# Performance work log

Measured on AMD Instinct MI355X. Metric: run time of the kernel, lower is better.

## Reference

```python
"""Hybrid parallel-branch decoder block (Griffin-style gated merge) with two causal token mixers.

Each layer does the following.
  xn = RMSNorm(x)
  One combined input projection of xn is split column-wise into: the MLA query latent, the MLA KV latent,
  the MLA decoupled rotary key, the differential-attention q/k/v, and the two branch gate pre-activations.
  Branch A is multi-head latent attention (DeepSeek-V3 style): low-rank q / kv latents, each RMSNormed and
  up-projected, plus a decoupled rotary key shared by all heads.
  Branch B is differential attention: (softmax(q1 k1^T) - lambda * softmax(q2 k2^T)) V, followed by a per-head
  RMSNorm and a (1 - lambda_init) scale. Partial rotary is applied to the first quarter of each head dim.
  Each branch is projected to D_MODEL, gated by sigmoid(xn W_g + b) per channel, summed, then passed through
  one output projection and added to the residual.
  A pre-RMSNorm dense SwiGLU FFN follows with a residual add.
After the last layer a final RMSNorm is applied.

Inputs: x (BATCH, SEQ, D_MODEL) float32; positions (BATCH, SEQ) int32; per-layer weights stacked on a
leading DEPTH axis. Output: (BATCH, SEQ, D_MODEL).
"""
import math
import jax, jax.numpy as jnp
from jax import lax
import numpy as np

D_MODEL = 1024
BATCH = 2
SEQ = 8192
DEPTH = 1

ROPE_THETA = 500000.0
NORM_EPS = 1e-6
BLOCK_Q = 128
MLA_HEADS = 8
MLA_NOPE_DIM = 64
MLA_ROPE_DIM = 32
MLA_QK_DIM = MLA_NOPE_DIM + MLA_ROPE_DIM
MLA_V_DIM = 64
MLA_Q_RANK = 384
MLA_KV_RANK = 256
MLA_WIDTH = MLA_HEADS * MLA_V_DIM
DIFF_HEADS = 4
DIFF_HEAD_DIM = 64
DIFF_V_DIM = 2 * DIFF_HEAD_DIM
DIFF_ROT_DIM = DIFF_HEAD_DIM // 4
DIFF_QK_WIDTH = DIFF_HEADS * 2 * DIFF_HEAD_DIM
DIFF_WIDTH = DIFF_HEADS * DIFF_V_DIM
N_BRANCHES = 2
IN_SIZES = (MLA_Q_RANK, MLA_KV_RANK, MLA_ROPE_DIM, DIFF_QK_WIDTH, DIFF_QK_WIDTH, DIFF_WIDTH, N_BRANCHES * D_MODEL)
IN_WIDTH = MLA_Q_RANK + MLA_KV_RANK + MLA_ROPE_DIM + 2 * DIFF_QK_WIDTH + DIFF_WIDTH + N_BRANCHES * D_MODEL
FFN_HIDDEN = ((-(-8 * D_MODEL // 3) + 255) // 256) * 256


def rmsnorm(x, g):
    xf = x.astype(jnp.float32)
    y = xf * lax.rsqrt(jnp.mean(xf * xf, axis=-1, keepdims=True) + NORM_EPS)
    return (y * g.astype(jnp.float32)).astype(x.dtype)


def apply_rope(x, positions, rot_dim):
    """Rotate-half rotary on the first rot_dim dims of x [B, S, ..., D]; positions [B, S]."""
    half = rot_dim // 2
    inv_freq = jnp.exp(-math.log(ROPE_THETA) * jnp.arange(half, dtype=jnp.float32) * (2.0 / rot_dim))
    ang = positions.astype(jnp.float32)[..., None] * inv_freq
    ang = ang.reshape(ang.shape[:2] + (1,) * (x.ndim - 3) + (half,))
    cos, sin = jnp.cos(ang), jnp.sin(ang)
    xr = x[..., :rot_dim].astype(jnp.float32)
    x1, x2 = xr[..., :half], xr[..., half:]
    rot = jnp.concatenate([x1 * cos - x2 * sin, x2 * cos + x1 * sin], axis=-1).astype(x.dtype)
    return jnp.concatenate([rot, x[..., rot_dim:]], axis=-1)


def causal_attention(q, k, v):
    """Causal softmax attention swept over 128-query blocks. q,k [B,S,H,Dk], v [B,S,H,Dv] -> [B,S,H,Dv]."""
    B, S, H, Dk = q.shape
    Dv = v.shape[-1]
    nb = S // BLOCK_Q
    scale = Dk ** -0.5
    qb = q.reshape(B, nb, BLOCK_Q, H, Dk).transpose(1, 0, 2, 3, 4)
    kpos = jnp.arange(S)

    def one_block(args):
        qi, i = args
        s = jnp.einsum('bqhd,bkhd->bhqk', qi, k).astype(jnp.float32) * scale
        qpos = i * BLOCK_Q + jnp.arange(BLOCK_Q)
        s = jnp.where(kpos[None, :] <= qpos[:, None], s, -jnp.inf)
        p = jax.nn.softmax(s, axis=-1).astype(v.dtype)
        return jnp.einsum('bhqk,bkhd->bqhd', p, v)

    out = lax.map(one_block, (qb, jnp.arange(nb)))
    return out.transpose(1, 0, 2, 3, 4).reshape(B, S, H, Dv)


def setup_inputs(seed: int = 0) -> dict:
    key = jax.random.key(seed)
    ks = jax.random.split(key, 24)

    def dense(k, fan_in, fan_out):
        return jax.random.normal(k, (DEPTH, fan_in, fan_out), jnp.float32) * fan_in ** -0.5

    def gain(k, n):
        return 1.0 + 0.02 * jax.random.normal(k, (DEPTH, n), jnp.float32)

    def small(k, n, s):
        return s * jax.random.normal(k, (DEPTH, n), jnp.float32)

    x = jax.random.normal(ks[0], (BATCH, SEQ, D_MODEL), jnp.float32)
    positions = jnp.broadcast_to(jnp.arange(SEQ, dtype=jnp.int32)[None, :], (BATCH, SEQ))
    return {
        "x": x,
        "positions": positions,
        "norm_mix_g": gain(ks[1], D_MODEL),
        "w_in": dense(ks[2], D_MODEL, IN_WIDTH),
        "b_gate": small(ks[3], N_BRANCHES * D_MODEL, 0.1),
        "mla_q_norm_g": gain(ks[4], MLA_Q_RANK),
        "mla_w_uq": dense(ks[5], MLA_Q_RANK, MLA_HEADS * MLA_QK_DIM),
        "mla_kv_norm_g": gain(ks[6], MLA_KV_RANK),
        "mla_w_ukv": dense(ks[7], MLA_KV_RANK, MLA_HEADS * (MLA_NOPE_DIM + MLA_V_DIM)),
        "diff_lambda_q1": small(ks[8], DIFF_HEAD_DIM, 0.1),
        "diff_lambda_k1": small(ks[9], DIFF_HEAD_DIM, 0.1),
        "diff_lambda_q2": small(ks[10], DIFF_HEAD_DIM, 0.1),
        "diff_lambda_k2": small(ks[11], DIFF_HEAD_DIM, 0.1),
        "diff_subln_g": gain(ks[12], DIFF_V_DIM),
        "w_branch_mla": dense(ks[13], MLA_WIDTH, D_MODEL),
        "w_branch_diff": dense(ks[14], DIFF_WIDTH, D_MODEL),
        "w_out": dense(ks[15], D_MODEL, D_MODEL),
        "norm_ffn_g": gain(ks[16], D_MODEL),
        "w_ffn_gate": dense(ks[17], D_MODEL, FFN_HIDDEN),
        "w_ffn_up": dense(ks[18], D_MODEL, FFN_HIDDEN),
        "w_ffn_down": dense(ks[19], FFN_HIDDEN, D_MODEL),
        "norm_final_g": 1.0 + 0.02 * jax.random.normal(ks[20], (D_MODEL,), jnp.float32),
    }


def reference(x, positions, norm_mix_g, w_in, b_gate, mla_q_norm_g, mla_w_uq, mla_kv_norm_g, mla_w_ukv,
              diff_lambda_q1, diff_lambda_k1, diff_lambda_q2, diff_lambda_k2, diff_subln_g,
              w_branch_mla, w_branch_diff, w_out, norm_ffn_g, w_ffn_gate, w_ffn_up, w_ffn_down, norm_final_g):
    B, S, _ = x.shape
    split_idx = [int(v) for v in np.cumsum(IN_SIZES)[:-1]]
    for l in range(DEPTH):
        xn = rmsnorm(x, norm_mix_g[l])
        proj = jnp.einsum('bsd,de->bse', xn, w_in[l])
        q_lat, kv_lat, k_rope, dq, dk, dv, gate_pre = jnp.split(proj, split_idx, axis=-1)

        q = jnp.einsum('bsr,re->bse', rmsnorm(q_lat, mla_q_norm_g[l]), mla_w_uq[l])
        q = q.reshape(B, S, MLA_HEADS, MLA_QK_DIM)
        q_nope, q_pe = q[..., :MLA_NOPE_DIM], apply_rope(q[..., MLA_NOPE_DIM:], positions, MLA_ROPE_DIM)
        kv = jnp.einsum('bsr,re->bse', rmsnorm(kv_lat, mla_kv_norm_g[l]), mla_w_ukv[l])
        kv = kv.reshape(B, S, MLA_HEADS, MLA_NOPE_DIM + MLA_V_DIM)
        k_nope, v_mla = kv[..., :MLA_NOPE_DIM], kv[..., MLA_NOPE_DIM:]
        k_pe = apply_rope(k_rope[:, :, None, :], positions, MLA_ROPE_DIM)
        q_mla = jnp.concatenate([q_nope, q_pe], axis=-1)
        k_mla = jnp.concatenate([k_nope, jnp.broadcast_to(k_pe, (B, S, MLA_HEADS, MLA_ROPE_DIM))], axis=-1)
        o_mla = causal_attention(q_mla, k_mla, v_mla).reshape(B, S, MLA_WIDTH)

        dq = apply_rope(dq.reshape(B, S, DIFF_HEADS, 2, DIFF_HEAD_DIM), positions, DIFF_ROT_DIM)
        dk = apply_rope(dk.reshape(B, S, DIFF_HEADS, 2, DIFF_HEAD_DIM), positions, DIFF_ROT_DIM)
        dv = dv.reshape(B, S, DIFF_HEADS, DIFF_V_DIM)
        o1 = causal_attention(dq[..., 0, :], dk[..., 0, :], dv)
        o2 = causal_attention(dq[..., 1, :], dk[..., 1, :], dv)
        lambda_init = 0.8 - 0.6 * math.exp(-0.3 * l)
        lam = (jnp.exp(jnp.sum(diff_lambda_q1[l].astype(jnp.float32) * diff_lambda_k1[l].astype(jnp.float32)))
               - jnp.exp(jnp.sum(diff_lambda_q2[l].astype(jnp.float32) * diff_lambda_k2[l].astype(jnp.float32)))
               + lambda_init).astype(o1.dtype)
        o_diff = rmsnorm(o1 - lam * o2, diff_subln_g[l]) * (1.0 - lambda_init)
        o_diff = o_diff.reshape(B, S, DIFF_WIDTH)

        gates = jax.nn.sigmoid(gate_pre + b_gate[l])
        g_mla, g_diff = gates[..., :D_MODEL], gates[..., D_MODEL:]
        merged = (g_mla * jnp.einsum('bse,ed->bsd', o_mla, w_branch_mla[l])
                  + g_diff * jnp.einsum('bse,ed->bsd', o_diff, w_branch_diff[l]))
        x = x + jnp.einsum('bsd,de->bse', merged, w_out[l])

        hn = rmsnorm(x, norm_ffn_g[l])
        hid = jax.nn.silu(jnp.einsum('bsd,df->bsf', hn, w_ffn_gate[l])) * jnp.einsum('bsd,df->bsf', hn, w_ffn_up[l])
        x = x + jnp.einsum('bsf,fd->bsd', hid, w_ffn_down[l])
    return rmsnorm(x, norm_final_g)
```

## Files before the change

kernel.hip:

```cpp
#include <hip/hip_runtime.h>
#include <hip/hip_cooperative_groups.h>
#include <cstdio>
#include <cstdint>
namespace cg = cooperative_groups;
namespace pg8 {
#define PG8_LAS __attribute__((address_space(3)))
typedef unsigned short bf16_t;
typedef short bf16x8 __attribute__((ext_vector_type(8)));
typedef float f32x4 __attribute__((ext_vector_type(4)));
typedef unsigned u32x4 __attribute__((ext_vector_type(4)));
constexpr int BM = 256, BK = 64, HALF = 128, HTB = HALF * BK * 2  , STAGE_BYTES = 8 * HTB, NXCD = 8, WGM = 8;

__host__ __device__ __forceinline__ int lds_byte(int r, int c) { const int st = (r >> 4) * 2 + (c >> 5), rr = r & 15, cc = c & 31, ob = rr * 64 + cc * 2; return st * 1024 + (ob ^ (((ob >> 9) & 1) << 5)); }
__host__ __device__ __forceinline__ void stage_rc(int b, int& R, int& C) { const int st = b / 1024, sb = b % 1024, swz = sb ^ (((sb >> 9) & 1) << 5); R = (st >> 1) * 16 + swz / 64; C = (st & 1) * 32 + (swz % 64) / 2; }
__host__ __device__ __forceinline__ int perm32(int rho) { const int n = rho >> 4, i = rho & 15; return 8 * (i >> 2) + 4 * n + (i & 3); }

struct Unit { int pm, pn; };
struct Gemm { const bf16_t* A; const bf16_t* Bt; int M, N, K; };

struct StaticOrder {
    int nM, nN, nwg, G, c;
    __host__ __device__ void init(int M, int N, int G_, int c_) { nM = M / BM; nN = N / BM; nwg = nM * nN; G = G_; c = c_; }
    __host__ __device__ bool next(int i, Unit& u) const {
        const long L = (long)i * G + c; if (L >= nwg) return false;
        int wgid = (int)L; { const int q = nwg / NXCD, r = nwg % NXCD, xcd = wgid % NXCD, off = wgid / NXCD; wgid = (xcd < r ? xcd * (q + 1) : r * (q + 1) + (xcd - r) * q) + off; }
        const int nig = WGM * nN, gid = wgid / nig, fm = gid * WGM, gsz = (nM - fm) < WGM ? (nM - fm) : WGM;
        u.pm = fm + ((wgid % nig) % gsz); u.pn = (wgid % nig) / gsz; return true;
    }
    __device__ __forceinline__ void a_ready(const Unit&) const {}
    __device__ __forceinline__ void done(const Unit&) const {}
};

typedef float f32x2_t __attribute__((ext_vector_type(2))); typedef __bf16 bf16x2_t __attribute__((ext_vector_type(2)));
__device__ __forceinline__ unsigned cvt_pk_bf16(float lo, float hi) { f32x2_t v = {lo, hi}; bf16x2_t b = __builtin_convertvector(v, bf16x2_t); return __builtin_bit_cast(unsigned, b); }
typedef float f32x2 __attribute__((ext_vector_type(2)));
template <class Epi, class Sched, bool ALIGN_EPI = false, bool SP2 = false>
__device__ __forceinline__ void gemm_phase(PG8_LAS unsigned char* lds, const Gemm g, const Sched& S, const Epi& E) {
    const int tid = threadIdx.x, wid = __builtin_amdgcn_readfirstlane(tid >> 6), lane = tid & 63, wr = wid >> 2, wc = wid & 3, fr = lane & 15, fq = lane >> 4;
    const int K = g.K, nt = K / BK;
    unsigned voffA[2], voffB[2];
#pragma unroll
    for (int i = 0; i < 2; ++i) { int R, C; stage_rc(tid * 16 + i * 8192, R, C); const int Rb = Epi::PERM ? ((R & ~31) + perm32(R & 31)) : R;
        voffA[i] = (unsigned)(R * K + C) * 2u; voffB[i] = (unsigned)(Rb * K + C) * 2u; }
    const size_t kstep = (size_t)(BK * 2);
    const size_t hstep = (size_t)HALF * K * 2;
    const size_t tstep = 2 * hstep;
    const unsigned ldsw = (unsigned)wid * 1024u;
    const int aoff = lds_byte(wr * 64 + fr, fq * 8), boff = lds_byte(wc * 32 + fr, fq * 8);
#define PG8_SA(b, h) (((b) * 2 + (h)) * HTB)
#define PG8_SB(b, h) ((4 + (b) * 2 + (h)) * HTB)
#define PG8_STAGE(bufoff, gbase, voff) do { _Pragma("unroll") for (int _i = 0; _i < 2; ++_i) \
        __builtin_amdgcn_global_load_lds((const unsigned*)((const char*)(gbase) + (voff)[_i]), (PG8_LAS unsigned*)(lds + (bufoff) + ldsw + _i * 8192), 16, 0, 0); } while (0)
#define PG8_LDA(dst, b, h) do { _Pragma("unroll") for (int m = 0; m < 4; ++m) _Pragma("unroll") for (int k = 0; k < 2; ++k) dst[m][k] = *(const PG8_LAS bf16x8*)(lds + PG8_SA(b, h) + aoff + m * 2048 + k * 1024); } while (0)
#define PG8_LDB(dst, b, h) do { _Pragma("unroll") for (int n = 0; n < 2; ++n) _Pragma("unroll") for (int k = 0; k < 2; ++k) dst[n][k] = *(const PG8_LAS bf16x8*)(lds + PG8_SB(b, h) + boff + n * 2048 + k * 1024); } while (0)
#define PG8_MMA(ai, bj, At, Bt) do { __builtin_amdgcn_s_setprio(1); _Pragma("unroll") for (int m = 0; m < 4; ++m) _Pragma("unroll") for (int n = 0; n < 2; ++n) _Pragma("unroll") for (int k = 0; k < 2; ++k) \
        acc[ai][bj][m][n] = __builtin_amdgcn_mfma_f32_16x16x32_bf16(Bt[n][k], At[m][k], acc[ai][bj][m][n], 0, 0, 0); __builtin_amdgcn_s_setprio(0); } while (0)
#define PG8_WAIT_V(n) asm volatile("s_waitcnt vmcnt(" #n ")" ::: "memory")
#define PG8_WAIT_L(n) asm volatile("s_waitcnt lgkmcnt(" #n ")" ::: "memory")
#define PG8_BAR __builtin_amdgcn_s_barrier()
#define PG8_SCHED __builtin_amdgcn_sched_barrier(0)
    Unit cur, nxt; int ui = 0;
    if (!S.next(0, cur)) return;
    f32x4 acc[2][2][4][2];
#pragma unroll
    for (int a = 0; a < 2; ++a)
#pragma unroll
        for (int b = 0; b < 2; ++b)
#pragma unroll
            for (int m = 0; m < 4; ++m)
#pragma unroll
                for (int n = 0; n < 2; ++n) acc[a][b][m][n] = (f32x4){0.f, 0.f, 0.f, 0.f};
    bf16x8 At[4][2], B0[2][2], B1[2][2];
    const char* cA = (const char*)g.A + (size_t)cur.pm * tstep; const char* cB = (const char*)g.Bt + (size_t)cur.pn * tstep;
    S.a_ready(cur);
    if constexpr (SP2) {
        PG8_STAGE(PG8_SB(0, 0), cB, voffB); PG8_STAGE(PG8_SB(0, 1), cB + hstep, voffB); PG8_STAGE(PG8_SA(0, 0), cA, voffA); PG8_STAGE(PG8_SA(0, 1), cA + hstep, voffA);
        if (wr == 1) PG8_BAR;
        PG8_WAIT_V(2); PG8_BAR;
        PG8_STAGE(PG8_SB(1, 0), cB + kstep, voffB); PG8_STAGE(PG8_SA(1, 0), cA + kstep, voffA); PG8_STAGE(PG8_SB(1, 1), cB + hstep + kstep, voffB);
        PG8_WAIT_V(6); PG8_BAR;
    } else {
        PG8_STAGE(PG8_SB(0, 0), cB, voffB); PG8_STAGE(PG8_SA(0, 0), cA, voffA); PG8_STAGE(PG8_SB(0, 1), cB + hstep, voffB); PG8_STAGE(PG8_SA(0, 1), cA + hstep, voffA);
        if (wr == 1) PG8_BAR;
        PG8_WAIT_V(4); PG8_BAR;
        PG8_STAGE(PG8_SB(1, 0), cB + kstep, voffB); PG8_STAGE(PG8_SA(1, 0), cA + kstep, voffA); PG8_STAGE(PG8_SB(1, 1), cB + hstep + kstep, voffB);
        PG8_WAIT_V(6); PG8_BAR;
    }
    for (;;) {
        const bool has_next = S.next(ui + 1, nxt);
        const char* nA = has_next ? (const char*)g.A + (size_t)nxt.pm * tstep : cA; const char* nB = has_next ? (const char*)g.Bt + (size_t)nxt.pn * tstep : cB;
#pragma unroll 1
        for (int t = 0; t < nt; t += 2) {
            const bool last = (t == nt - 2);
            const char* a1 = cA + (size_t)(t + 1) * kstep;
            const char* a2 = last ? nA : cA + (size_t)(t + 2) * kstep; const char* b2 = last ? nB : cB + (size_t)(t + 2) * kstep;
            const char* a3 = a2 + kstep; const char* b3 = b2 + kstep;
            if (last && has_next) S.a_ready(nxt);
            if constexpr (SP2) {
            PG8_LDB(B0, 0, 0); PG8_LDB(B1, 0, 1); PG8_SCHED; PG8_LDA(At, 0, 0); PG8_STAGE(PG8_SA(1, 1), a1 + hstep, voffA);
            PG8_WAIT_V(8); PG8_WAIT_L(0); PG8_BAR; PG8_MMA(0, 0, At, B0); PG8_MMA(0, 1, At, B1); PG8_BAR; PG8_SCHED;
            PG8_LDA(At, 0, 1); PG8_STAGE(PG8_SB(0, 0), b2, voffB); PG8_STAGE(PG8_SB(0, 1), b2 + hstep, voffB); PG8_STAGE(PG8_SA(0, 0), a2, voffA);
            PG8_WAIT_V(8); PG8_WAIT_L(0); PG8_BAR; PG8_MMA(1, 0, At, B0); PG8_MMA(1, 1, At, B1); PG8_BAR; PG8_SCHED;
            PG8_LDB(B0, 1, 0); PG8_LDB(B1, 1, 1); PG8_SCHED; PG8_LDA(At, 1, 0); PG8_STAGE(PG8_SA(0, 1), a2 + hstep, voffA);
            PG8_WAIT_V(8); PG8_WAIT_L(0); PG8_BAR; PG8_MMA(0, 0, At, B0); PG8_MMA(0, 1, At, B1); PG8_BAR; PG8_SCHED;
            PG8_LDA(At, 1, 1); PG8_STAGE(PG8_SB(1, 0), b3, voffB); PG8_STAGE(PG8_SB(1, 1), b3 + hstep, voffB); PG8_STAGE(PG8_SA(1, 0), a3, voffA);
            PG8_WAIT_V(8); PG8_WAIT_L(0); PG8_BAR; PG8_MMA(1, 0, At, B0); PG8_MMA(1, 1, At, B1); PG8_BAR; PG8_SCHED;
            } else {
            PG8_LDB(B0, 0, 0); PG8_SCHED; PG8_LDA(At, 0, 0); PG8_STAGE(PG8_SA(1, 1), a1 + hstep, voffA);
            PG8_WAIT_L(8); PG8_BAR; PG8_WAIT_L(0); PG8_MMA(0, 0, At, B0); PG8_BAR; PG8_SCHED;
            PG8_LDB(B1, 0, 1); PG8_STAGE(PG8_SB(0, 0), b2, voffB);
            PG8_BAR; PG8_WAIT_L(0); PG8_MMA(0, 1, At, B1); PG8_BAR;
            PG8_LDA(At, 0, 1); PG8_STAGE(PG8_SA(0, 0), a2, voffA);
            PG8_BAR; PG8_WAIT_L(0); PG8_MMA(1, 0, At, B0); PG8_BAR; PG8_SCHED;
            PG8_STAGE(PG8_SB(0, 1), b2 + hstep, voffB);
            PG8_WAIT_V(6); PG8_BAR; PG8_MMA(1, 1, At, B1); PG8_BAR;
            PG8_LDB(B0, 1, 0); PG8_SCHED; PG8_LDA(At, 1, 0); PG8_STAGE(PG8_SA(0, 1), a2 + hstep, voffA);
            PG8_WAIT_L(8); PG8_BAR; PG8_WAIT_L(0); PG8_MMA(0, 0, At, B0); PG8_BAR; PG8_SCHED;
            PG8_LDB(B1, 1, 1); PG8_STAGE(PG8_SB(1, 0), b3, voffB);
            PG8_BAR; PG8_WAIT_L(0); PG8_MMA(0, 1, At, B1); PG8_BAR;
            PG8_LDA(At, 1, 1); PG8_STAGE(PG8_SA(1, 0), a3, voffA);
            PG8_BAR; PG8_WAIT_L(0); PG8_MMA(1, 0, At, B0); PG8_BAR; PG8_SCHED;
// ... 247 lines not shown
                asm volatile("" ::: "memory");
            }
    }
};
template <int STEP> struct EpiBranch {
    static constexpr bool PERM = false, AFTER_DRAIN = false;
    const bf16* GATES; float* TMP; bf16* MERGED;
    __device__ __forceinline__ void operator()(const f32x4 (&acc)[2][2][4][2], const Unit& u, int wr, int wc, int fr, int fq) const {
        const int row0 = u.pm * 256 + wr * 64 + fr, col0 = u.pn * 256 + wc * 32 + 4 * fq;
#pragma unroll
        for (int ai = 0; ai < 2; ++ai)
#pragma unroll
            for (int m = 0; m < 4; ++m) {
                const int row = row0 + ai * 128 + m * 16;
#pragma unroll
                for (int bj = 0; bj < 2; ++bj)
#pragma unroll
                    for (int n = 0; n < 2; ++n) {
                        const int col = col0 + bj * 128 + n * 16;
                        const v2u gw = *(const v2u*)(GATES + (size_t)row * 2048 + STEP * 1024 + col);
                        const f32x4 g = {bf2f(gw.x & 0xffffu), bf2f(gw.x >> 16), bf2f(gw.y & 0xffffu), bf2f(gw.y >> 16)};
                        float* tp = TMP + (size_t)row * 1024 + col;
                        if (STEP == 0) *(f32x4*)tp = acc[ai][bj][m][n] * g;
                        else { const f32x4 t = *(const f32x4*)tp; *(v2u*)(MERGED + (size_t)row * 1024 + col) = pack4(t + acc[ai][bj][m][n] * g); }
                    }
            }
    }
};
struct EpiRes {
    static constexpr bool PERM = false, AFTER_DRAIN = false;
    const float* base; float* out; bf16* outb; float* ss;
    __device__ __forceinline__ void operator()(const f32x4 (&acc)[2][2][4][2], const Unit& u, int wr, int wc, int fr, int fq) const {
        const int row0 = u.pm * 256 + wr * 64 + fr, col0 = u.pn * 256 + wc * 32 + 4 * fq;
#pragma unroll
        for (int ai = 0; ai < 2; ++ai)
#pragma unroll
            for (int m = 0; m < 4; ++m) {
                const int row = row0 + ai * 128 + m * 16; float s = 0.f;
#pragma unroll
                for (int bj = 0; bj < 2; ++bj)
#pragma unroll
                    for (int n = 0; n < 2; ++n) {
                        const size_t off = (size_t)row * 1024 + col0 + bj * 128 + n * 16;
                        const f32x4 v = *(const f32x4*)(base + off) + acc[ai][bj][m][n];
                        s += (v[0] * v[0] + v[1] * v[1]) + (v[2] * v[2] + v[3] * v[3]);
                        *(f32x4*)(out + off) = v;
                        if (outb) *(v2u*)(outb + off) = pack4(v);
                    }
                s += __shfl_xor(s, 16); s += __shfl_xor(s, 32);
                if (fq == 0) ss[(size_t)row * 16 + u.pn * 4 + wc] = s;
            }
    }
};
struct EpiSwiglu {
    static constexpr bool PERM = true, AFTER_DRAIN = false;
    bf16* H; const float* ss1;
    __device__ __forceinline__ void operator()(const f32x4 (&acc)[2][2][4][2], const Unit& u, int wr, int wc, int fr, int fq) const {
        const int row0 = u.pm * 256 + wr * 64 + fr, col0 = u.pn * 128 + wc * 32 + 8 * fq;
#pragma unroll
        for (int ai = 0; ai < 2; ++ai)
#pragma unroll
            for (int m = 0; m < 4; ++m) {
                const int row = row0 + ai * 128 + m * 16;
                float sq = 0.f;
#pragma unroll
                for (int k = 0; k < 4; ++k) { const f32x4 p = *(const f32x4*)(ss1 + (size_t)row * 16 + 4 * k); sq += (p[0] + p[1]) + (p[2] + p[3]); }
                const float rs = rsqrtf(sq * (1.f / 1024.f) + EPS);
                f32x4 o[2];
#pragma unroll
                for (int n = 0; n < 2; ++n) {
                    const f32x4 g = acc[ai][0][m][n] * rs, up = acc[ai][1][m][n] * rs;
#pragma unroll
                    for (int j = 0; j < 4; ++j) o[n][j] = g[j] * sigmoidf_(g[j]) * up[j];
                }
                *(v4u*)(H + (size_t)row * FF + col0) = pack8(o[0], o[1]);
            }
    }
};

template <int DK, int DV>
__device__ __forceinline__ void attn_unit(LAS unsigned char* lds, const bf16* Qp, int ldq, const bf16* Kp, int ldk, const bf16* VTp, bf16* Op, int ldo, int qb) {
    constexpr int KC = DK / 8, KP = DK * 2 + 16, VP = 144, KTB = 64 * KP, BUF = KTB + DV * VP;
    constexpr int KCH = 64 * KC, VCH = DV * 8, NKL = (KCH + 511) / 512, NVL = VCH / 512, NDB = DV / 32, NQC = DK / 16;
    const int tid = threadIdx.x, lane = tid & 63, w = __builtin_amdgcn_readfirstlane(tid >> 6), q = lane & 31, hi = lane >> 5;
    const bool grpB = w >= 4;
    const int q0 = qb * 256, NT = 4 * (qb + 1);
    LAS bf16x8* qsp = (LAS bf16x8*)(lds + 3 * BUF + w * (NQC * 1024)) + lane;
    { const bf16* qrow = Qp + (size_t)(q0 + 32 * w + q) * ldq + 8 * hi;
#pragma unroll
      for (int c = 0; c < NQC; ++c) qsp[c * 64] = *(const bf16x8*)(qrow + 16 * c); }
    v4u kra[NKL], vra[NVL], krb[NKL], vrb[NVL];
#define ATT_LOAD(t, KR, VR) do { \
    _Pragma("unroll") for (int i_ = 0; i_ < NKL; ++i_) { int id_ = tid + 512 * i_; if ((KCH % 512 != 0) && id_ >= KCH) id_ -= 512; { const int r_ = id_ / KC, c_ = id_ % KC; KR[i_] = *(const v4u*)(Kp + (size_t)(64 * (t) + r_) * ldk + c_ * 8); } } \
    _Pragma("unroll") for (int i_ = 0; i_ < NVL; ++i_) { const int id_ = tid + 512 * i_; const int d_ = id_ >> 3, c_ = id_ & 7; VR[i_] = *(const v4u*)(VTp + (size_t)d_ * SEQ + 64 * (t) + c_ * 8); } } while (0)
#define ATT_STORE(boff, KR, VR) do { \
    _Pragma("unroll") for (int i_ = 0; i_ < NKL; ++i_) { int id_ = tid + 512 * i_; if ((KCH % 512 != 0) && id_ >= KCH) id_ -= 512; { const int r_ = id_ / KC, c_ = id_ % KC; *(LAS v4u*)(lds + (boff) + r_ * KP + c_ * 16) = KR[i_]; } } \
    _Pragma("unroll") for (int i_ = 0; i_ < NVL; ++i_) { const int id_ = tid + 512 * i_; const int d_ = id_ >> 3, c_ = id_ & 7; *(LAS v4u*)(lds + (boff) + KTB + d_ * VP + c_ * 16) = VR[i_]; } } while (0)
#define ATT_QK(boff) do { \
    const LAS unsigned char* kb_ = lds + (boff) + q * KP + hi * 16; \
    _Pragma("unroll") for (int c = 0; c < NQC; ++c) { \
        const bf16x8 a0 = *(const LAS bf16x8*)(kb_ + c * 32), a1 = *(const LAS bf16x8*)(kb_ + 32 * KP + c * 32), qc = qsp[c * 64]; \
        if (c == 0) { s0 = __builtin_amdgcn_mfma_f32_32x32x16_bf16(a0, qc, zacc, 0, 0, 0); s1 = __builtin_amdgcn_mfma_f32_32x32x16_bf16(a1, qc, zacc, 0, 0, 0); } \
        else { s0 = __builtin_amdgcn_mfma_f32_32x32x16_bf16(a0, qc, s0, 0, 0, 0); s1 = __builtin_amdgcn_mfma_f32_32x32x16_bf16(a1, qc, s1, 0, 0, 0); } } } while (0)
#define ATT_BAR() do { asm volatile("s_waitcnt lgkmcnt(0)" ::: "memory"); __builtin_amdgcn_s_barrier(); asm volatile("" ::: "memory"); } while (0)
#define ATT_STEP(t, KRL, VRL, KRS, VRS) do { \
    const int t_ = (t); \
    { const int tl_ = t_ + 3 < NT ? t_ + 3 : NT - 1; ATT_LOAD(tl_, KRL, VRL); }     \
    const int tb = t_ - (NT - 4); \
    const bool act = tb < 0 || 64 * tb <= 32 * w + 31, actn = (t_ + 1 < NT) && (tb + 1 < 0 || 64 * (tb + 1) <= 32 * w + 31); \
    v4u pw[4]; \
    if (act) { \
        if (tb >= 0) { const int qrel = 32 * w + q, kb0 = 64 * tb + 4 * hi; \
            _Pragma("unroll") for (int r = 0; r < 16; ++r) { const int kv = kb0 + (r & 3) + 8 * (r >> 2); if (kv > qrel) s0[r] = -INFINITY; if (kv + 32 > qrel) s1[r] = -INFINITY; } } \
        float mxa = fmaxf(fmaxf(s0[0], s0[1]), s0[2]), mxb = fmaxf(fmaxf(s1[0], s1[1]), s1[2]); \
        mxa = fmaxf(fmaxf(mxa, s0[3]), s0[4]); mxb = fmaxf(fmaxf(mxb, s1[3]), s1[4]); \
        _Pragma("unroll") for (int r = 5; r < 15; r += 2) { mxa = fmaxf(fmaxf(mxa, s0[r]), s0[r + 1]); mxb = fmaxf(fmaxf(mxb, s1[r]), s1[r + 1]); } \
        float mx = fmaxf(fmaxf(mxa, mxb), fmaxf(s0[15], s1[15])); \
        mx = fmaxf(mx, __shfl_xor(mx, 32)); \
        if (__any(mx > mrun)) { \
            const float mn = fmaxf(mrun, mx), alpha = __builtin_amdgcn_exp2f(mrun - mn); mrun = mn; lrun *= alpha; \
            _Pragma("unroll") for (int db = 0; db < NDB; ++db) _Pragma("unroll") for (int r = 0; r < 16; ++r) o[db][r] *= alpha; } \
        s0 = s0 - mrun; s1 = s1 - mrun; \
        _Pragma("unroll") for (int r = 0; r < 16; ++r) { s0[r] = __builtin_amdgcn_exp2f(s0[r]); s1[r] = __builtin_amdgcn_exp2f(s1[r]); } \
        { const f32x16 sm = s0 + s1; \
          lrun += (((sm[0] + sm[1]) + (sm[2] + sm[3])) + ((sm[4] + sm[5]) + (sm[6] + sm[7]))) + (((sm[8] + sm[9]) + (sm[10] + sm[11])) + ((sm[12] + sm[13]) + (sm[14] + sm[15]))); } \
        _Pragma("unroll") for (int c4 = 0; c4 < 4; ++c4) { const int b8 = 8 * (c4 & 1); \
            if (c4 < 2) { pw[c4].x = cvt_pk_bf16(s0[b8 + 0], s0[b8 + 1]); pw[c4].y = cvt_pk_bf16(s0[b8 + 2], s0[b8 + 3]); pw[c4].z = cvt_pk_bf16(s0[b8 + 4], s0[b8 + 5]); pw[c4].w = cvt_pk_bf16(s0[b8 + 6], s0[b8 + 7]); } \
            else        { pw[c4].x = cvt_pk_bf16(s1[b8 + 0], s1[b8 + 1]); pw[c4].y = cvt_pk_bf16(s1[b8 + 2], s1[b8 + 3]); pw[c4].z = cvt_pk_bf16(s1[b8 + 4], s1[b8 + 5]); pw[c4].w = cvt_pk_bf16(s1[b8 + 6], s1[b8 + 7]); } } \
    } \
    ATT_BAR(); \
    if (act) { \
        const LAS unsigned char* vb_ = lds + bcur + KTB + q * VP + hi * 16; \
        _Pragma("unroll") for (int c4 = 0; c4 < 4; ++c4) { \
            const bf16x8 pb = __builtin_bit_cast(bf16x8, pw[c4]); \
            _Pragma("unroll") for (int db = 0; db < NDB; ++db) { \
                const bf16x8 va = *(const LAS bf16x8*)(vb_ + db * 32 * VP + c4 * 32); \
                o[db] = __builtin_amdgcn_mfma_f32_32x32x16_bf16(va, pb, o[db], 0, 0, 0); } } \
    } \
    if (actn) ATT_QK(bnext); \
    ATT_STORE(bfree, KRS, VRS); \
    ATT_BAR(); \
    { const int tmp_ = bcur; bcur = bnext; bnext = bfree; bfree = tmp_; } } while (0)

    ATT_LOAD(0, kra, vra); ATT_LOAD(1, krb, vrb);
    ATT_STORE(0, kra, vra); ATT_STORE(BUF, krb, vrb);
    ATT_LOAD(2, krb, vrb);
    __syncthreads();
    float mrun = -1e30f, lrun = 0.f;
    f32x16 o[NDB];
#pragma unroll
    for (int db = 0; db < NDB; ++db)
#pragma unroll
        for (int r = 0; r < 16; ++r) o[db][r] = 0.f;
    f32x16 s0, s1;
    const f32x16 zacc = {0.f, 0.f, 0.f, 0.f, 0.f, 0.f, 0.f, 0.f, 0.f, 0.f, 0.f, 0.f, 0.f, 0.f, 0.f, 0.f};
    ATT_QK(0);
    if (grpB) ATT_BAR();
    int bcur = 0, bnext = BUF, bfree = 2 * BUF;
#pragma unroll 1
    for (int t = 0; t < NT; t += 2) {
        ATT_STEP(t, kra, vra, krb, vrb);
        ATT_STEP(t + 1, krb, vrb, kra, vra);
    }
    if (!grpB) ATT_BAR();
#undef ATT_BAR
#undef ATT_LOAD
#undef ATT_STORE
#undef ATT_QK
#undef ATT_STEP
    lrun += __shfl_xor(lrun, 32);
    const float inv = 1.f / lrun;
    bf16* orow = Op + (size_t)(q0 + 32 * w + q) * ldo + 4 * hi;
#pragma unroll
    for (int db = 0; db < NDB; ++db)
#pragma unroll
        for (int g = 0; g < 4; ++g) {
            const f32x4 v = {o[db][4 * g] * inv, o[db][4 * g + 1] * inv, o[db][4 * g + 2] * inv, o[db][4 * g + 3] * inv};
            *(v2u*)(orow + 32 * db + 8 * g) = pack4(v);
        }
}

__device__ __forceinline__ void tr_item(const float* W, int Nsrc, int src0, const float* g, bf16* WT, int Kdim, int dst_row0, int k0, LAS float* scr, int lane) {
#pragma unroll 8
    for (int i = 0; i < 32; ++i) { const int kk = 2 * i + (lane >> 5); float v = 0.f; if (src0 >= 0) { v = W[(size_t)(k0 + kk) * Nsrc + src0 + (lane & 31)]; if (g) v *= g[k0 + kk]; } scr[kk * 33 + (lane & 31)] = v; }
    LDS_WAIT(); asm volatile("" ::: "memory");
    const int c = lane & 7;
#pragma unroll
    for (int j = 0; j < 4; ++j) { const int n = (lane >> 3) + 8 * j; const LAS float* s = scr + (8 * c) * 33 + n;
        v4u o; o.x = pk2(s[0 * 33], s[1 * 33]); o.y = pk2(s[2 * 33], s[3 * 33]); o.z = pk2(s[4 * 33], s[5 * 33]); o.w = pk2(s[6 * 33], s[7 * 33]);
        *(v4u*)(WT + (size_t)(dst_row0 + n) * Kdim + k0 + 8 * c) = o; }
    LDS_WAIT(); asm volatile("" ::: "memory");
}
__device__ __forceinline__ int inproj_src(int pc) {
    if (pc < 512) return 672 + pc;
    if (pc < 1024) return 1184 + (pc - 512);
    if (pc < 1536) return 1696 + (pc - 1024);
    if (pc < 3584) return 2208 + (pc - 1536);
    if (pc < 3968) return pc - 3584;
    if (pc < 4224) return 384 + (pc - 3968);
    if (pc < 4256) return 640 + (pc - 4224);
    return -1;
}

typedef unsigned v4u_xb __attribute__((ext_vector_type(4)));
#define XB_TMO      128
#define XB_XCNT(j)  (256  + 64 * (j))
#define XB_XSUB(j)  (1280 + 64 * (j))
#define XB_XGEN(j)  (2304 + 64 * (j))
#define XB_TOP      3328
#define XB_TOPGEN   3392
#define XCD_BAR_WORDS 3456
#define XB_SPIN_CAP (1u << 18)

__device__ __forceinline__ unsigned xb_ld(unsigned* p)              { return __hip_atomic_load(p, __ATOMIC_RELAXED, __HIP_MEMORY_SCOPE_AGENT); }
__device__ __forceinline__ unsigned xb_add(unsigned* p, unsigned v) { return __hip_atomic_fetch_add(p, v, __ATOMIC_RELAXED, __HIP_MEMORY_SCOPE_AGENT); }
__device__ __forceinline__ unsigned xb_xcc_id() { return (unsigned)__builtin_amdgcn_s_getreg((3 << 11) | 20) & 0xFu; }
#define XB_SPIN(cond, bar) do { unsigned _sp = 0; while (cond) { __builtin_amdgcn_s_sleep(1); \
    if ((++_sp & 255u) == 0u) { if (xb_ld(&(bar)[XB_TMO])) break; if (_sp > XB_SPIN_CAP) { atomicAdd(&(bar)[XB_TMO], 1u); break; } } } } while (0)

struct XcdBarrier {
    unsigned* bar; unsigned x;
    volatile LAS unsigned* st;
};

__device__ __forceinline__ XcdBarrier xcd_barrier_post(unsigned* bar, volatile LAS unsigned* st) {
    XcdBarrier b; b.bar = bar; b.x = xb_xcc_id(); b.st = st;
    if (threadIdx.x == 0) (void)xb_add(&bar[XB_XCNT(b.x)], 1u);
    return b;
}
__device__ __forceinline__ void xcd_barrier_complete(unsigned* bar, unsigned x, unsigned& nloc, unsigned& nx) {
    const unsigned G = gridDim.x * gridDim.y * gridDim.z;
    unsigned sum, cnt, mine, sp = 0u;
    for (;;) {
        sum = 0u; cnt = 0u; mine = 0u;
#pragma unroll
        for (unsigned j = 0; j < 16; ++j) { const unsigned c = xb_ld(&bar[XB_XCNT(j)]); sum += c; cnt += (c > 0u) ? 1u : 0u; mine = (j == x) ? c : mine; }
        if (sum == G) break;
        __builtin_amdgcn_s_sleep(1);
        if ((++sp & 255u) == 0u) { if (xb_ld(&bar[XB_TMO])) break; if (sp > XB_SPIN_CAP) { atomicAdd(&bar[XB_TMO], 1u); break; } }
    }
    nloc = mine > 0u ? mine : 1u; nx = cnt > 0u ? cnt : 1u;
}

__device__ __forceinline__ void xcd_barrier(const XcdBarrier& b) {
    asm volatile("s_waitcnt vmcnt(0)" ::: "memory");
    __syncthreads();
    if (threadIdx.x == 0) {
        unsigned* bar = b.bar;
        __builtin_amdgcn_s_waitcnt(0);
        unsigned nloc = b.st[0], nx = b.st[1];
        if (nloc == 0u) { xcd_barrier_complete(bar, b.x, nloc, nx); b.st[0] = nloc; b.st[1] = nx; }
        const unsigned old = xb_add(&bar[XB_XSUB(b.x)], 1u);
        const unsigned gen = old / nloc;
        if (old + 1u == (gen + 1u) * nloc) {
            __builtin_amdgcn_fence(__ATOMIC_RELEASE, "agent");
            asm volatile("s_waitcnt vmcnt(0)" ::: "memory");
            const unsigned og = xb_add(&bar[XB_TOP], 1u);
            const unsigned tg = og / nx;
            if (og + 1u == (tg + 1u) * nx) xb_add(&bar[XB_TOPGEN], 1u);
            else XB_SPIN(xb_ld(&bar[XB_TOPGEN]) == tg, bar);
            __builtin_amdgcn_fence(__ATOMIC_ACQUIRE, "agent");
            xb_add(&bar[XB_XGEN(b.x)], 1u);
            asm volatile("s_waitcnt vmcnt(0)" ::: "memory");
        } else {
            XB_SPIN(xb_ld(&bar[XB_XGEN(b.x)]) == gen, bar);
            __builtin_amdgcn_fence(__ATOMIC_ACQUIRE, "agent");
            asm volatile("s_waitcnt vmcnt(0)" ::: "memory");
        }
    }
    __syncthreads();
}

#define GRID_SYNC() xcd_barrier(xbar)
struct Args {
    const float* x; const int* positions; const float *norm_mix_g, *w_in, *b_gate, *mla_q_norm_g, *mla_w_uq, *mla_kv_norm_g, *mla_w_ukv;
    const float *lq1, *lk1, *lq2, *lk2, *subln_g, *w_branch_mla, *w_branch_diff, *w_out, *norm_ffn_g, *w_ffn_gate, *w_ffn_up, *w_ffn_down, *norm_final_g;
    float* out; unsigned char* ws;
};

__global__ void __launch_bounds__(512, 2) fwd_megakernel(Args a) {
    extern __shared__ __attribute__((aligned(16))) unsigned char lds_raw[];
    LAS unsigned char* lds = (LAS unsigned char*)lds_raw;
    cg::grid_group grid = cg::this_grid();
    const int tid = threadIdx.x, lane = tid & 63, wave = __builtin_amdgcn_readfirstlane(tid >> 6);
    const int G = gridDim.x, bx = blockIdx.x;
    const int vcu = (G % 8 == 0) ? (bx % 8) * (G / 8) + bx / 8 : bx;
    const int gw = vcu * 8 + wave, NGW = G * 8;
    unsigned char* ws = a.ws;
    for (int u_ = tid; u_ < 64; u_ += 512) ((LAS unsigned*)(lds + 131072))[u_] = 0u;
    __syncthreads();
    grid.sync();
    XcdBarrier xbar = xcd_barrier_post((unsigned*)(ws + WS_SS) + 4096, (volatile LAS unsigned*)(lds + 131072 + 32));
    float* ssq = (float*)(ws + WS_PART); float* sskv = ssq + (size_t)M * 16; float* ss1 = sskv + (size_t)M * 16; float* ss2 = ss1 + (size_t)M * 16;
    float* tdc = (float*)(ws + WS_TAB); float* tds = tdc + (size_t)M * 8; float* tmc = tds + (size_t)M * 8; float* tms = tmc + (size_t)M * 16;
    bf16 *W1 = (bf16*)(ws + WS_W1), *W2A = (bf16*)(ws + WS_W2A), *W2B = (bf16*)(ws + WS_W2B), *W3A = (bf16*)(ws + WS_W3A), *W3B = (bf16*)(ws + WS_W3B), *W4 = (bf16*)(ws + WS_W4), *W5 = (bf16*)(ws + WS_W5), *W6 = (bf16*)(ws + WS_W6);
    bf16 *XN = (bf16*)(ws + WS_XN), *QL = (bf16*)(ws + WS_QL), *KVL = (bf16*)(ws + WS_KVL), *OM = (bf16*)(ws + WS_OM), *ODR = (bf16*)(ws + WS_ODR);
    bf16 *QD = (bf16*)(ws + WS_QD), *ODN = (bf16*)(ws + WS_ODN), *KD = (bf16*)(ws + WS_KD), *VDT = (bf16*)(ws + WS_VDT), *MERGED = (bf16*)(ws + WS_MERGED);
    bf16 *QM = (bf16*)(ws + WS_QM), *KM = (bf16*)(ws + WS_KM), *VMT = (bf16*)(ws + WS_VMT), *X1B = (bf16*)(ws + WS_X1B), *HB = (bf16*)(ws + WS_H);
    float* TMP = (float*)(ws + WS_TMP);
    bf16* GATES = (bf16*)a.out;

    if (PH(0)) {
        LAS float* scr = (LAS float*)(lds + wave * 16384);
        constexpr int I1 = 16 * (N1 / 32), I2A = 6 * 24, I2B = 4 * 32, I3 = 8 * 32, I4 = 16 * 32, I5 = 16 * (2 * FF / 32), I6 = (FF / 64) * 32;
        constexpr int NITEMS = I1 + I2A + I2B + 2 * I3 + I4 + I5 + I6;
        for (int it = gw; it < NITEMS; it += NGW) {
            int r = it;
            if (r < I1) { const int nb = r % (N1 / 32), kb = r / (N1 / 32); tr_item(a.w_in, 4256, inproj_src(32 * nb), nullptr, W1, 1024, 32 * nb, 64 * kb, scr, lane); continue; } r -= I1;
            if (r < I2A) { const int nb = r % 24, kb = r / 24; tr_item(a.mla_w_uq, 768, 32 * nb, a.mla_q_norm_g, W2A, 384, 32 * nb, 64 * kb, scr, lane); continue; } r -= I2A;
            if (r < I2B) { const int nb = r % 32, kb = r / 32; tr_item(a.mla_w_ukv, 1024, 32 * nb, a.mla_kv_norm_g, W2B, 256, 32 * nb, 64 * kb, scr, lane); continue; } r -= I2B;
            if (r < I3) { const int nb = r % 32, kb = r / 32; tr_item(a.w_branch_mla, 1024, 32 * nb, nullptr, W3A, 512, 32 * nb, 64 * kb, scr, lane); continue; } r -= I3;
            if (r < I3) { const int nb = r % 32, kb = r / 32; tr_item(a.w_branch_diff, 1024, 32 * nb, nullptr, W3B, 512, 32 * nb, 64 * kb, scr, lane); continue; } r -= I3;
            if (r < I4) { const int nb = r % 32, kb = r / 32; tr_item(a.w_out, 1024, 32 * nb, nullptr, W4, 1024, 32 * nb, 64 * kb, scr, lane); continue; } r -= I4;
            if (r < I5) { const int nb = r % (2 * FF / 32), kb = r / (2 * FF / 32); const int pc = 32 * nb, tile = pc >> 8, inner = pc & 255;
                const float* W = inner < 128 ? a.w_ffn_gate : a.w_ffn_up; tr_item(W, FF, 128 * tile + (inner & 127), a.norm_ffn_g, W5, 1024, pc, 64 * kb, scr, lane); continue; } r -= I5;
            { const int nb = r % 32, kb = r / 32; tr_item(a.w_ffn_down, 1024, 32 * nb, nullptr, W6, FF, 32 * nb, 64 * kb, scr, lane); }
        }
        for (int m = gw; m < M; m += NGW) {
            const f32x4* xr = (const f32x4*)(a.x + (size_t)m * D) + lane; const f32x4* gr = (const f32x4*)a.norm_mix_g + lane;
            f32x4 v[4]; float s = 0.f;
#pragma unroll
            for (int j = 0; j < 4; ++j) { v[j] = xr[64 * j]; s += (v[j][0] * v[j][0] + v[j][1] * v[j][1]) + (v[j][2] * v[j][2] + v[j][3] * v[j][3]); }
            const float rs = rsqrtf(wave_sum(s) * (1.f / D) + EPS);
            v2u* o8 = (v2u*)(XN + (size_t)m * D) + lane;
#pragma unroll
            for (int j = 0; j < 4; ++j) o8[64 * j] = pack4(v[j] * rs * gr[64 * j]);
        }
        const int gt = vcu * 512 + tid, NGT = G * 512;
        for (int i = gt; i < M * 24; i += NGT) {
            const int tok = i / 24, f = i % 24; const float pos = (float)a.positions[tok];
            const bool dm = f >= 8; const int fi = dm ? f - 8 : f;
            const float inv = expf((-13.122363377404328f * (float)fi) * (dm ? (2.0f / 32.0f) : (2.0f / 16.0f)));
            const float ang = pos * inv;
            const double ad = (double)ang, kd = rint(ad * 0.15915494309189535), rd = ad - kd * 6.283185307179586;
            const float rr = (float)rd, cs = __cosf(rr), sn = __sinf(rr);
            if (dm) { tmc[(size_t)tok * 16 + fi] = cs; tms[(size_t)tok * 16 + fi] = sn; } else { tdc[(size_t)tok * 8 + fi] = cs; tds[(size_t)tok * 8 + fi] = sn; }
        }
    }
    GRID_SYNC();

    if (PH(1)) {
        pg8::Gemm g{XN, W1, M, N1, D}; pg8::StaticOrder S; S.init(M, N1, G, bx);
        EpiInProj E{QD, KD, VDT, GATES, QL, KVL, KM, a.b_gate, tdc, tds, tmc, tms, ssq, sskv};
        pg8::gemm_phase<EpiInProj, pg8::StaticOrder, true, true>(lds, g, S, E);
    }
    GRID_SYNC();

    if (PH(2)) {
        pg8::Gemm g{KVL, W2B, M, 1024, 256}; pg8::StaticOrder S; S.init(M, 1024, G, bx);
        EpiKVup E{KM, VMT, sskv};
        pg8::gemm_phase<EpiKVup, pg8::StaticOrder, true, true>(lds, g, S, E);
    }
    __syncthreads();
    if (PH(3)) {
        pg8::Gemm g{QL, W2A, M, 768, 384}; pg8::StaticOrder S; S.init(M, 768, G, bx);
        EpiQup E{QM, ssq, tmc, tms};
        pg8::gemm_phase<EpiQup, pg8::StaticOrder, true, true>(lds, g, S, E);
    }
    GRID_SYNC();

    if (PH(4)) {
#pragma unroll 1
        for (int j = vcu; j < 512; j += G) {
            const int i = j >> 8, v = j & 255, bh = v >> 4, s = v & 15;
            const int b = bh >> 3, h = bh & 7, qb = (i == 0) ? s : 31 - s;
            attn_unit<96, 64>(lds, QM + (size_t)b * SEQ * 768 + h * 96, 768, KM + (size_t)b * SEQ * 768 + h * 96, 768, VMT + (size_t)(b * 8 + h) * 64 * SEQ, OM + (size_t)b * SEQ * 512 + h * 64, 512, qb);
        }
#pragma unroll 1
        for (int j = 512 + vcu; j < 1024; j += G) {
            const int i = j >> 8, v = j & 255, bh = v >> 4, s = v & 15;
            const int b = bh >> 3, h = (bh >> 1) & 3, c = bh & 1, qb = (i == 2) ? 15 - s : 16 + s;
            attn_unit<64, 128>(lds, QD + (size_t)b * SEQ * 512 + (h * 2 + c) * 64, 512, KD + (size_t)b * SEQ * 512 + (h * 2 + c) * 64, 512, VDT + (size_t)(b * 4 + h) * 128 * SEQ, ODR + (size_t)b * SEQ * 1024 + (h * 2 + c) * 128, 1024, qb);
        }
    }
    GRID_SYNC();

    if (PH(5)) {
        pg8::Gemm g{OM, W3A, M, D, 512}; pg8::StaticOrder S; S.init(M, D, G, bx);
        EpiBranch<0> E{GATES, TMP, MERGED};
        pg8::gemm_phase<EpiBranch<0>, pg8::StaticOrder, true, true>(lds, g, S, E);
    }
    if (PH(6)) {
        const float d1 = wave_sum(a.lq1[lane] * a.lk1[lane]), d2 = wave_sum(a.lq2[lane] * a.lk2[lane]);
        const float lam = expf(d1) - expf(d2) + LAMBDA_INIT;
        f32x4 g0 = *(const f32x4*)(a.subln_g + 8 * (lane & 15)), g1 = *(const f32x4*)(a.subln_g + 8 * (lane & 15) + 4);
        g0 = g0 * (1.f - LAMBDA_INIT); g1 = g1 * (1.f - LAMBDA_INIT);
        for (int m = gw; m < M; m += NGW) {
            const int h = lane >> 4, dd = 8 * (lane & 15);
            const v4u w1 = *(const v4u*)(ODR + (size_t)m * 1024 + h * 256 + dd), w2 = *(const v4u*)(ODR + (size_t)m * 1024 + h * 256 + 128 + dd);
            float v[8];
#pragma unroll
            for (int k = 0; k < 4; ++k) { v[2 * k] = bf2f(w1[k] & 0xffffu) - lam * bf2f(w2[k] & 0xffffu); v[2 * k + 1] = bf2f(w1[k] >> 16) - lam * bf2f(w2[k] >> 16); }
            float s = 0.f;
#pragma unroll
            for (int k = 0; k < 8; ++k) s += v[k] * v[k];
            s += __shfl_xor(s, 1); s += __shfl_xor(s, 2); s += __shfl_xor(s, 4); s += __shfl_xor(s, 8);
            const float rs = rsqrtf(s * (1.f / 128.f) + EPS);
            const f32x4 o0 = {v[0] * rs * g0[0], v[1] * rs * g0[1], v[2] * rs * g0[2], v[3] * rs * g0[3]}, o1 = {v[4] * rs * g1[0], v[5] * rs * g1[1], v[6] * rs * g1[2], v[7] * rs * g1[3]};
            *(v4u*)(ODN + (size_t)m * 512 + h * 128 + dd) = pack8(o0, o1);
        }
    }
    GRID_SYNC();

    if (PH(7)) {
        pg8::Gemm g{ODN, W3B, M, D, 512}; pg8::StaticOrder S; S.init(M, D, G, bx);
        EpiBranch<1> E{GATES, TMP, MERGED};
        pg8::gemm_phase<EpiBranch<1>, pg8::StaticOrder, true, true>(lds, g, S, E);
    }
    GRID_SYNC();

    if (PH(8)) {
        pg8::Gemm g{MERGED, W4, M, D, D}; pg8::StaticOrder S; S.init(M, D, G, bx);
        EpiRes E{a.x, a.out, X1B, ss1};
        pg8::gemm_phase<EpiRes, pg8::StaticOrder, true, true>(lds, g, S, E);
    }
    GRID_SYNC();

    if (PH(9)) {
        pg8::Gemm g{X1B, W5, M, 2 * FF, D}; pg8::StaticOrder S; S.init(M, 2 * FF, G, bx);
        EpiSwiglu E{HB, ss1};
        pg8::gemm_phase<EpiSwiglu, pg8::StaticOrder, true, true>(lds, g, S, E);
    }
    GRID_SYNC();

    if (PH(10)) {
        pg8::Gemm g{HB, W6, M, D, FF}; pg8::StaticOrder S; S.init(M, D, G, bx);
        EpiRes E{a.out, a.out, nullptr, ss2};
        pg8::gemm_phase<EpiRes, pg8::StaticOrder, true, true>(lds, g, S, E);
    }
    GRID_SYNC();

    if (PH(11)) for (int m = gw; m < M; m += NGW) {
        f32x4* xr = (f32x4*)(a.out + (size_t)m * D) + lane; const f32x4* gr = (const f32x4*)a.norm_final_g + lane;
        float sq = ss2[(size_t)m * 16 + (lane & 15)];
        sq += __shfl_xor(sq, 1); sq += __shfl_xor(sq, 2); sq += __shfl_xor(sq, 4); sq += __shfl_xor(sq, 8);
        const float rs = rsqrtf(sq * (1.f / D) + EPS);
#pragma unroll
        for (int j = 0; j < 4; ++j) xr[64 * j] = xr[64 * j] * rs * gr[64 * j];
    }
}

extern "C" void kernel_launch(void* const* d_in, const int* in_sizes, int n_in, void* d_out, int out_size, void* d_ws, size_t ws_size, hipStream_t stream) {
    static int grid = 0;
    if (grid == 0) {
        if (n_in != 22 || in_sizes[0] != M * D || out_size != M * D || ws_size < WS_END) { fprintf(stderr, "kernel_launch: unexpected shapes (n_in %d, ws %zu)\n", n_in, ws_size); grid = -1; return; }
        int dev = 0, cus = 0, per_cu = 0;
        hipGetDevice(&dev); hipDeviceGetAttribute(&cus, hipDeviceAttributeMultiprocessorCount, dev);
        hipFuncSetAttribute((const void*)fwd_megakernel, hipFuncAttributeMaxDynamicSharedMemorySize, LDS_BYTES);
        hipOccupancyMaxActiveBlocksPerMultiprocessor(&per_cu, (const void*)fwd_megakernel, 512, LDS_BYTES);
        if (per_cu < 1) { fprintf(stderr, "kernel_launch: occupancy query says %d blocks per CU\n", per_cu); per_cu = 1; }
        grid = cus * (per_cu > 1 ? 1 : per_cu);
        (void)hipGetLastError();
    }
    if (grid < 0) return;
    if (hipMemsetAsync(d_ws, 0, 65536, stream) != hipSuccess) { fprintf(stderr, "kernel_launch: memset failed\n"); return; }
    Args a{};
    a.x = (const float*)d_in[0]; a.positions = (const int*)d_in[1]; a.norm_mix_g = (const float*)d_in[2]; a.w_in = (const float*)d_in[3]; a.b_gate = (const float*)d_in[4];
    a.mla_q_norm_g = (const float*)d_in[5]; a.mla_w_uq = (const float*)d_in[6]; a.mla_kv_norm_g = (const float*)d_in[7]; a.mla_w_ukv = (const float*)d_in[8];
    a.lq1 = (const float*)d_in[9]; a.lk1 = (const float*)d_in[10]; a.lq2 = (const float*)d_in[11]; a.lk2 = (const float*)d_in[12]; a.subln_g = (const float*)d_in[13];
    a.w_branch_mla = (const float*)d_in[14]; a.w_branch_diff = (const float*)d_in[15]; a.w_out = (const float*)d_in[16]; a.norm_ffn_g = (const float*)d_in[17];
    a.w_ffn_gate = (const float*)d_in[18]; a.w_ffn_up = (const float*)d_in[19]; a.w_ffn_down = (const float*)d_in[20]; a.norm_final_g = (const float*)d_in[21];
    a.out = (float*)d_out; a.ws = (unsigned char*)d_ws;
    void* args[] = {&a};
    hipError_t e = hipLaunchCooperativeKernel((const void*)fwd_megakernel, dim3(grid), dim3(512), args, LDS_BYTES, stream);
    if (e != hipSuccess) fprintf(stderr, "cooperative launch failed: %s (grid %d)\n", hipGetErrorString(e), grid);
}
```

Before: 1.305 ms.

## Defer non-inproj weight transposes into the in-proj GEMM phase, process two rows per wave

Phase 0 now transposes only the in-projection weights before the grid sync, together with the input RMSNorm and rotary tables. The remaining weight transposes move into phase 1, running after each block's in-proj GEMM tiles so blocks left idle by the GEMM tail absorb that work. The input RMSNorm and the final RMSNorm each handle two rows per wave to increase memory-level parallelism, and the transpose loop is fully unrolled. An opaque asm barrier on threadIdx also changes how the compiler schedules and allocates registers in the GEMM and attention units.

```diff
diff --git a/kernel.hip b/kernel.hip
--- a/kernel.hip
+++ b/kernel.hip
@@ -36,7 +36,8 @@
 typedef float f32x2 __attribute__((ext_vector_type(2)));
 template <class Epi, class Sched, bool ALIGN_EPI = false, bool SP2 = false>
 __device__ __forceinline__ void gemm_phase(PG8_LAS unsigned char* lds, const Gemm g, const Sched& S, const Epi& E) {
-    const int tid = threadIdx.x, wid = __builtin_amdgcn_readfirstlane(tid >> 6), lane = tid & 63, wr = wid >> 2, wc = wid & 3, fr = lane & 15, fq = lane >> 4;
+    int tid_ = threadIdx.x; asm volatile("" : "+v"(tid_));
+    const int tid = tid_, wid = __builtin_amdgcn_readfirstlane(tid >> 6), lane = tid & 63, wr = wid >> 2, wc = wid & 3, fr = lane & 15, fq = lane >> 4;
     const int K = g.K, nt = K / BK;
     unsigned voffA[2], voffB[2];
 #pragma unroll
@@ -450,7 +451,8 @@
 __device__ __forceinline__ void attn_unit(LAS unsigned char* lds, const bf16* Qp, int ldq, const bf16* Kp, int ldk, const bf16* VTp, bf16* Op, int ldo, int qb) {
     constexpr int KC = DK / 8, KP = DK * 2 + 16, VP = 144, KTB = 64 * KP, BUF = KTB + DV * VP;
     constexpr int KCH = 64 * KC, VCH = DV * 8, NKL = (KCH + 511) / 512, NVL = VCH / 512, NDB = DV / 32, NQC = DK / 16;
-    const int tid = threadIdx.x, lane = tid & 63, w = __builtin_amdgcn_readfirstlane(tid >> 6), q = lane & 31, hi = lane >> 5;
+    int tid_ = threadIdx.x; asm volatile("" : "+v"(tid_));
+    const int tid = tid_, lane = tid & 63, w = __builtin_amdgcn_readfirstlane(tid >> 6), q = lane & 31, hi = lane >> 5;
     const bool grpB = w >= 4;
     const int q0 = qb * 256, NT = 4 * (qb + 1);
     LAS bf16x8* qsp = (LAS bf16x8*)(lds + 3 * BUF + w * (NQC * 1024)) + lane;
@@ -549,7 +551,7 @@
 }
 
 __device__ __forceinline__ void tr_item(const float* W, int Nsrc, int src0, const float* g, bf16* WT, int Kdim, int dst_row0, int k0, LAS float* scr, int lane) {
-#pragma unroll 8
+#pragma unroll 32
     for (int i = 0; i < 32; ++i) { const int kk = 2 * i + (lane >> 5); float v = 0.f; if (src0 >= 0) { v = W[(size_t)(k0 + kk) * Nsrc + src0 + (lane & 31)]; if (g) v *= g[k0 + kk]; } scr[kk * 33 + (lane & 31)] = v; }
     LDS_WAIT(); asm volatile("" ::: "memory");
     const int c = lane & 7;
@@ -672,7 +674,46 @@
         LAS float* scr = (LAS float*)(lds + wave * 16384);
         constexpr int I1 = 16 * (N1 / 32), I2A = 6 * 24, I2B = 4 * 32, I3 = 8 * 32, I4 = 16 * 32, I5 = 16 * (2 * FF / 32), I6 = (FF / 64) * 32;
         constexpr int NITEMS = I1 + I2A + I2B + 2 * I3 + I4 + I5 + I6;
-        for (int it = gw; it < NITEMS; it += NGW) {
+        for (int it = gw; it < I1; it += NGW) { const int nb = it % (N1 / 32), kb = it / (N1 / 32); tr_item(a.w_in, 4256, inproj_src(32 * nb), nullptr, W1, 1024, 32 * nb, 64 * kb, scr, lane); }
+        for (int m = gw; m < M; m += 2 * NGW) {
+            const int m2 = m + NGW < M ? m + NGW : m;
+            const f32x4* xr = (const f32x4*)(a.x + (size_t)m * D) + lane; const f32x4* xr2 = (const f32x4*)(a.x + (size_t)m2 * D) + lane; const f32x4* gr = (const f32x4*)a.norm_mix_g + lane;
+            f32x4 v[4], v2[4]; float s = 0.f, s2 = 0.f;
+#pragma unroll
+            for (int j = 0; j < 4; ++j) { v[j] = xr[64 * j]; v2[j] = xr2[64 * j]; }
+#pragma unroll
+            for (int j = 0; j < 4; ++j) { s += (v[j][0] * v[j][0] + v[j][1] * v[j][1]) + (v[j][2] * v[j][2] + v[j][3] * v[j][3]); s2 += (v2[j][0] * v2[j][0] + v2[j][1] * v2[j][1]) + (v2[j][2] * v2[j][2] + v2[j][3] * v2[j][3]); }
+            const float rs = rsqrtf(wave_sum(s) * (1.f / D) + EPS), rs2 = rsqrtf(wave_sum(s2) * (1.f / D) + EPS);
+            v2u* o8 = (v2u*)(XN + (size_t)m * D) + lane; v2u* o82 = (v2u*)(XN + (size_t)m2 * D) + lane;
+#pragma unroll
+            for (int j = 0; j < 4; ++j) { const f32x4 g = gr[64 * j]; o8[64 * j] = pack4(v[j] * rs * g); o82[64 * j] = pack4(v2[j] * rs2 * g); }
+        }
+        const int gt = vcu * 512 + tid, NGT = G * 512;
+        for (int i = gt; i < M * 24; i += NGT) {
+            const int tok = i / 24, f = i % 24; const float pos = (float)a.positions[tok];
+            const bool dm = f >= 8; const int fi = dm ? f - 8 : f;
+            const float inv = expf((-13.122363377404328f * (float)fi) * (dm ? (2.0f / 32.0f) : (2.0f / 16.0f)));
+            const float ang = pos * inv;
+            const double ad = (double)ang, kd = rint(ad * 0.15915494309189535), rd = ad - kd * 6.283185307179586;
+            const float rr = (float)rd, cs = __cosf(rr), sn = __sinf(rr);
+            if (dm) { tmc[(size_t)tok * 16 + fi] = cs; tms[(size_t)tok * 16 + fi] = sn; } else { tdc[(size_t)tok * 8 + fi] = cs; tds[(size_t)tok * 8 + fi] = sn; }
+        }
+    }
+    GRID_SYNC();
+
+    if (PH(1)) {
+        pg8::Gemm g{XN, W1, M, N1, D}; pg8::StaticOrder S; S.init(M, N1, G, bx);
+        EpiInProj E{QD, KD, VDT, GATES, QL, KVL, KM, a.b_gate, tdc, tds, tmc, tms, ssq, sskv};
+        pg8::gemm_phase<EpiInProj, pg8::StaticOrder, true, true>(lds, g, S, E);
+        {
+            constexpr int I1 = 16 * (N1 / 32), I2A = 6 * 24, I2B = 4 * 32, I3 = 8 * 32, I4 = 16 * 32, I5 = 16 * (2 * FF / 32), I6 = (FF / 64) * 32;
+            constexpr int NITEMS = I1 + I2A + I2B + 2 * I3 + I4 + I5 + I6;
+            const int nextra = ((M / 256) * (N1 / 256)) % G;
+            const int first = (nextra * 4 <= G) ? nextra : 0;
+            if (bx >= first) {
+                LAS float* scr = (LAS float*)(lds + wave * 16384);
+                const int dgw = (bx - first) * 8 + wave, DNGW = (G - first) * 8;
+        for (int it = I1 + dgw; it < NITEMS; it += DNGW) {
             int r = it;
             if (r < I1) { const int nb = r % (N1 / 32), kb = r / (N1 / 32); tr_item(a.w_in, 4256, inproj_src(32 * nb), nullptr, W1, 1024, 32 * nb, 64 * kb, scr, lane); continue; } r -= I1;
             if (r < I2A) { const int nb = r % 24, kb = r / 24; tr_item(a.mla_w_uq, 768, 32 * nb, a.mla_q_norm_g, W2A, 384, 32 * nb, 64 * kb, scr, lane); continue; } r -= I2A;
@@ -684,33 +725,8 @@
                 const float* W = inner < 128 ? a.w_ffn_gate : a.w_ffn_up; tr_item(W, FF, 128 * tile + (inner & 127), a.norm_ffn_g, W5, 1024, pc, 64 * kb, scr, lane); continue; } r -= I5;
             { const int nb = r % 32, kb = r / 32; tr_item(a.w_ffn_down, 1024, 32 * nb, nullptr, W6, FF, 32 * nb, 64 * kb, scr, lane); }
         }
-        for (int m = gw; m < M; m += NGW) {
-            const f32x4* xr = (const f32x4*)(a.x + (size_t)m * D) + lane; const f32x4* gr = (const f32x4*)a.norm_mix_g + lane;
-            f32x4 v[4]; float s = 0.f;
-#pragma unroll
-            for (int j = 0; j < 4; ++j) { v[j] = xr[64 * j]; s += (v[j][0] * v[j][0] + v[j][1] * v[j][1]) + (v[j][2] * v[j][2] + v[j][3] * v[j][3]); }
-            const float rs = rsqrtf(wave_sum(s) * (1.f / D) + EPS);
-            v2u* o8 = (v2u*)(XN + (size_t)m * D) + lane;
-#pragma unroll
-            for (int j = 0; j < 4; ++j) o8[64 * j] = pack4(v[j] * rs * gr[64 * j]);
-        }
-        const int gt = vcu * 512 + tid, NGT = G * 512;
-        for (int i = gt; i < M * 24; i += NGT) {
-            const int tok = i / 24, f = i % 24; const float pos = (float)a.positions[tok];
-            const bool dm = f >= 8; const int fi = dm ? f - 8 : f;
-            const float inv = expf((-13.122363377404328f * (float)fi) * (dm ? (2.0f / 32.0f) : (2.0f / 16.0f)));
-            const float ang = pos * inv;
-            const double ad = (double)ang, kd = rint(ad * 0.15915494309189535), rd = ad - kd * 6.283185307179586;
-            const float rr = (float)rd, cs = __cosf(rr), sn = __sinf(rr);
-            if (dm) { tmc[(size_t)tok * 16 + fi] = cs; tms[(size_t)tok * 16 + fi] = sn; } else { tdc[(size_t)tok * 8 + fi] = cs; tds[(size_t)tok * 8 + fi] = sn; }
-        }
-    }
-    GRID_SYNC();
-
-    if (PH(1)) {
-        pg8::Gemm g{XN, W1, M, N1, D}; pg8::StaticOrder S; S.init(M, N1, G, bx);
-        EpiInProj E{QD, KD, VDT, GATES, QL, KVL, KM, a.b_gate, tdc, tds, tmc, tms, ssq, sskv};
-        pg8::gemm_phase<EpiInProj, pg8::StaticOrder, true, true>(lds, g, S, E);
+            }
+        }
     }
     GRID_SYNC();
 
@@ -798,13 +814,18 @@
     }
     GRID_SYNC();
 
-    if (PH(11)) for (int m = gw; m < M; m += NGW) {
-        f32x4* xr = (f32x4*)(a.out + (size_t)m * D) + lane; const f32x4* gr = (const f32x4*)a.norm_final_g + lane;
-        float sq = ss2[(size_t)m * 16 + (lane & 15)];
+    if (PH(11)) for (int m = gw; m < M; m += 2 * NGW) {
+        const int m2 = m + NGW < M ? m + NGW : m;
+        f32x4* xr = (f32x4*)(a.out + (size_t)m * D) + lane; f32x4* xr2 = (f32x4*)(a.out + (size_t)m2 * D) + lane; const f32x4* gr = (const f32x4*)a.norm_final_g + lane;
+        float sq = ss2[(size_t)m * 16 + (lane & 15)], sq2 = ss2[(size_t)m2 * 16 + (lane & 15)];
+        f32x4 v[4], v2[4];
+#pragma unroll
+        for (int j = 0; j < 4; ++j) { v[j] = xr[64 * j]; v2[j] = xr2[64 * j]; }
         sq += __shfl_xor(sq, 1); sq += __shfl_xor(sq, 2); sq += __shfl_xor(sq, 4); sq += __shfl_xor(sq, 8);
-        const float rs = rsqrtf(sq * (1.f / D) + EPS);
-#pragma unroll
-        for (int j = 0; j < 4; ++j) xr[64 * j] = xr[64 * j] * rs * gr[64 * j];
+        sq2 += __shfl_xor(sq2, 1); sq2 += __shfl_xor(sq2, 2); sq2 += __shfl_xor(sq2, 4); sq2 += __shfl_xor(sq2, 8);
+        const float rs = rsqrtf(sq * (1.f / D) + EPS), rs2 = rsqrtf(sq2 * (1.f / D) + EPS);
+#pragma unroll
+        for (int j = 0; j < 4; ++j) { const f32x4 g = gr[64 * j]; xr[64 * j] = v[j] * rs * g; if (m2 != m) xr2[64 * j] = v2[j] * rs2 * g; }
     }
 }
 
```

After: 1.257 ms. 1.04x faster.
